# Kernel optimization log

Measured on AMD Instinct MI355X. Metric: run time of the kernel, lower is better.

The kernel has to match this reference:

```python
"""Hybrid chunk-causal streaming-encoder trunk, DEPTH layers over all SEQ positions.

Even layers: parallel head groups of (A) multi-scale causal pooling mixer and (B) short gated
convolution mixer sharing one combined input projection and one output projection.
Odd layers: (C) gated linear attention (GLA, chunked form with a low-rank data-dependent gate).
Every layer: pre-RMSNorm token mixer + residual, pre-RMSNorm gated ConvFFN + residual.
Final RMSNorm.

Inputs: x (BATCH, SEQ, D_MODEL) float32 plus per-layer parameters (stacked by layer type).
Output: (BATCH, SEQ, D_MODEL).
"""
import jax, jax.numpy as jnp
from jax import lax

D_MODEL = 1024
BATCH = 8
SEQ = 4096
DEPTH = 2

CHUNK = 64
N_EVEN = (DEPTH + 1) // 2
N_ODD = DEPTH // 2
EPS = 1e-6

POOL_WINDOWS = (2, 4, 8, 16)
POOL_GROUP = D_MODEL // 8
POOL_WIDTH = POOL_GROUP * len(POOL_WINDOWS)
SC_WIDTH = D_MODEL // 2
CONV_WIDTH = 3
AB_IN = POOL_WIDTH + 3 * SC_WIDTH
AB_OUT = POOL_WIDTH + SC_WIDTH
GLA_HEADS = 4
GLA_DK = D_MODEL // 2
GLA_DV = D_MODEL
GLA_HK = GLA_DK // GLA_HEADS
GLA_HV = GLA_DV // GLA_HEADS
GLA_RANK = 16
GLA_TAU = 16.0
GLA_IN = 2 * GLA_DK + 2 * GLA_DV + GLA_RANK
D_FF = 2816


def rmsnorm(x, g):
    xf = x.astype(jnp.float32)
    y = xf * lax.rsqrt(jnp.mean(xf * xf, axis=-1, keepdims=True) + EPS)
    return (y * g.astype(jnp.float32)).astype(x.dtype)


def causal_dwconv(u, w, b):
    """Depthwise causal conv over positions. u (B,S,C), w (K,C) with w[K-1] on the current frame."""
    k = w.shape[0]
    s = u.shape[1]
    up = jnp.pad(u, ((0, 0), (k - 1, 0), (0, 0)))
    y = b
    for i in range(k):
        y = y + up[:, i:i + s] * w[i]
    return y


def pool_mixer(u, w, b, scale):
    """u (B,S,POOL_WIDTH): group g takes trailing mean over POOL_WINDOWS[g] frames minus the frame,
    then a per-group linear map and a per-channel scale."""
    bsz, s, _ = u.shape
    t = jnp.arange(1, s + 1, dtype=jnp.float32)[None, :, None]
    uf = u.astype(jnp.float32)
    outs = []
    for gi, win in enumerate(POOL_WINDOWS):
        ug = uf[..., gi * POOL_GROUP:(gi + 1) * POOL_GROUP]
        c = jnp.cumsum(ug, axis=1)
        c_lag = jnp.pad(c, ((0, 0), (win, 0), (0, 0)))[:, :s]
        mean = (c - c_lag) / jnp.minimum(t, float(win))
        outs.append(mean - ug)
    p = jnp.stack(outs, axis=2).astype(u.dtype)
    y = jnp.einsum('bsgc,gcd->bsgd', p, w).reshape(bsz, s, POOL_WIDTH) + b
    return y * scale


def gla_mixer(h, w_g2, b_g, norm_g):
    """h (B,S,GLA_IN) from the combined projection. Returns gated, normed GLA output (B,S,GLA_DV)."""
    bsz, s, _ = h.shape
    f32 = jnp.float32
    q, k, v, r, gl = jnp.split(h, [GLA_DK, 2 * GLA_DK, 2 * GLA_DK + GLA_DV, 2 * GLA_DK + 2 * GLA_DV], axis=-1)
    g = jax.nn.log_sigmoid((gl @ w_g2 + b_g).astype(f32)) / GLA_TAU
    n = s // CHUNK

    def heads(t, hd):
        return t.astype(f32).reshape(bsz, n, CHUNK, GLA_HEADS, hd).transpose(0, 3, 1, 2, 4)

    q = heads(q, GLA_HK) * (GLA_HK ** -0.5)
    k = heads(k, GLA_HK)
    v = heads(v, GLA_HV)
    bcum = jnp.cumsum(heads(g, GLA_HK), axis=3)
    b_last = bcum[:, :, :, -1:]
    q_in = q * jnp.exp(bcum)
    k_in = k * jnp.exp(-bcum)
    mask = jnp.tril(jnp.ones((CHUNK, CHUNK), dtype=bool))
    att = jnp.where(mask, jnp.einsum('bhnlk,bhnmk->bhnlm', q_in, k_in), 0.0)
    o_intra = jnp.einsum('bhnlm,bhnmv->bhnlv', att, v)
    kv = jnp.einsum('bhnlk,bhnlv->bhnkv', k * jnp.exp(b_last - bcum), v)
    decay = jnp.exp(b_last[:, :, :, 0])

    def step(state, inp):
        kv_n, d_n = inp
        return d_n[..., None] * state + kv_n, state

    init = jnp.zeros((bsz, GLA_HEADS, GLA_HK, GLA_HV), f32)
    _, states = lax.scan(step, init, (jnp.moveaxis(kv, 2, 0), jnp.moveaxis(decay, 2, 0)))
    states = jnp.moveaxis(states, 0, 2)
    o = o_intra + jnp.einsum('bhnlk,bhnkv->bhnlv', q_in, states)
    o = o.transpose(0, 2, 3, 1, 4).reshape(bsz, s, GLA_HEADS, GLA_HV)
    o = o * lax.rsqrt(jnp.mean(o * o, axis=-1, keepdims=True) + EPS) * norm_g.astype(f32)
    o = o.reshape(bsz, s, GLA_DV) * jax.nn.silu(r.astype(f32))
    return o.astype(h.dtype)


def conv_ffn(h, w_up, conv_w, conv_b, w_down):
    u, v = jnp.split(h @ w_up, 2, axis=-1)
    u = causal_dwconv(u, conv_w, conv_b)
    return (jax.nn.gelu(u, approximate=False) * v) @ w_down


def setup_inputs(seed: int = 0) -> dict:
    key = jax.random.key(seed)
    ks = jax.random.split(key, 24)
    nrm = jax.random.normal
    f = jnp.float32
    return {
        "x": nrm(ks[0], (BATCH, SEQ, D_MODEL), f),
        "mix_norm": 1.0 + 0.02 * nrm(ks[1], (DEPTH, D_MODEL), f),
        "ffn_norm": 1.0 + 0.02 * nrm(ks[2], (DEPTH, D_MODEL), f),
        "ab_w_in": nrm(ks[3], (N_EVEN, D_MODEL, AB_IN), f) * D_MODEL ** -0.5,
        "pool_w": nrm(ks[4], (N_EVEN, len(POOL_WINDOWS), POOL_GROUP, POOL_GROUP), f) * POOL_GROUP ** -0.5,
        "pool_b": 0.02 * nrm(ks[5], (N_EVEN, POOL_WIDTH), f),
        "pool_scale": 1.0 + 0.02 * nrm(ks[6], (N_EVEN, POOL_WIDTH), f),
        "sc_conv_w": nrm(ks[7], (N_EVEN, CONV_WIDTH, SC_WIDTH), f) * CONV_WIDTH ** -0.5,
        "sc_conv_b": 0.02 * nrm(ks[8], (N_EVEN, SC_WIDTH), f),
        "ab_w_out": nrm(ks[9], (N_EVEN, AB_OUT, D_MODEL), f) * AB_OUT ** -0.5,
        "gla_w_in": nrm(ks[10], (N_ODD, D_MODEL, GLA_IN), f) * D_MODEL ** -0.5,
        "gla_w_g2": nrm(ks[11], (N_ODD, GLA_RANK, GLA_DK), f) * GLA_RANK ** -0.5,
        "gla_b_g": 0.1 * nrm(ks[12], (N_ODD, GLA_DK), f),
        "gla_norm": 1.0 + 0.02 * nrm(ks[13], (N_ODD, GLA_HV), f),
        "gla_w_out": nrm(ks[14], (N_ODD, GLA_DV, D_MODEL), f) * GLA_DV ** -0.5,
        "ffn_w_up": nrm(ks[15], (DEPTH, D_MODEL, 2 * D_FF), f) * D_MODEL ** -0.5,
        "ffn_conv_w": nrm(ks[16], (DEPTH, CONV_WIDTH, D_FF), f) * CONV_WIDTH ** -0.5,
        "ffn_conv_b": 0.02 * nrm(ks[17], (DEPTH, D_FF), f),
        "ffn_w_down": nrm(ks[18], (DEPTH, D_FF, D_MODEL), f) * D_FF ** -0.5,
        "final_norm": 1.0 + 0.02 * nrm(ks[19], (D_MODEL,), f),
    }


def reference(x, mix_norm, ffn_norm, ab_w_in, pool_w, pool_b, pool_scale, sc_conv_w, sc_conv_b,
              ab_w_out, gla_w_in, gla_w_g2, gla_b_g, gla_norm, gla_w_out, ffn_w_up, ffn_conv_w,
              ffn_conv_b, ffn_w_down, final_norm):
    for l in range(DEPTH):
        hn = rmsnorm(x, mix_norm[l])
        i = l // 2
        if l % 2 == 0:
            h = hn @ ab_w_in[i]
            pu, sb, sc, sx = jnp.split(h, [POOL_WIDTH, POOL_WIDTH + SC_WIDTH, POOL_WIDTH + 2 * SC_WIDTH], axis=-1)
            ya = pool_mixer(pu, pool_w[i], pool_b[i], pool_scale[i])
            yb = sb * causal_dwconv(sc * sx, sc_conv_w[i], sc_conv_b[i])
            y = jnp.concatenate([ya, yb], axis=-1) @ ab_w_out[i]
        else:
            y = gla_mixer(hn @ gla_w_in[i], gla_w_g2[i], gla_b_g[i], gla_norm[i]) @ gla_w_out[i]
        x = x + y
        x = x + conv_ffn(rmsnorm(x, ffn_norm[l]), ffn_w_up[l], ffn_conv_w[l], ffn_conv_b[l], ffn_w_down[l])
    return rmsnorm(x, final_norm)
```

## Files before the change

kernel.hip:

```cpp
#include <hip/hip_runtime.h>
#include <hip/hip_cooperative_groups.h>
#include <cstdio>
#include <cstdint>
namespace cg = cooperative_groups;
__device__ __forceinline__ int fresh_tid() { int t = threadIdx.x; asm volatile("" : "+v"(t)); return t; }
namespace pg8 {
#define PG8_LAS __attribute__((address_space(3)))
typedef unsigned short bf16_t;
typedef short bf16x8 __attribute__((ext_vector_type(8)));
typedef float f32x4 __attribute__((ext_vector_type(4)));
typedef unsigned u32x4 __attribute__((ext_vector_type(4)));
constexpr int BM = 256, BK = 64, HALF = 128, HTB = HALF * BK * 2  , STAGE_BYTES = 8 * HTB, NXCD = 8, WGM = 8;

__host__ __device__ __forceinline__ int lds_byte(int r, int c) { const int st = (r >> 4) * 2 + (c >> 5), rr = r & 15, cc = c & 31, ob = rr * 64 + cc * 2; return st * 1024 + (ob ^ (((ob >> 9) & 1) << 5)); }
__host__ __device__ __forceinline__ void stage_rc(int b, int& R, int& C) { const int st = b / 1024, sb = b % 1024, swz = sb ^ (((sb >> 9) & 1) << 5); R = (st >> 1) * 16 + swz / 64; C = (st & 1) * 32 + (swz % 64) / 2; }
__host__ __device__ __forceinline__ int perm32(int rho) { const int n = rho >> 4, i = rho & 15; return 8 * (i >> 2) + 4 * n + (i & 3); }

struct Unit { int pm, pn; };
struct Gemm { const bf16_t* A; const bf16_t* Bt; int M, N, K; };

struct StaticOrder {
    int nM, nN, nwg, G, c;
    __host__ __device__ void init(int M, int N, int G_, int c_) { nM = M / BM; nN = N / BM; nwg = nM * nN; G = G_; c = c_; }
    __host__ __device__ bool next(int i, Unit& u) const {
// ... 332 lines not shown
    float tv[32];
#pragma unroll
    for (int i = 0; i < 32; ++i) { const int kk = 2 * i + (lane >> 5); tv[i] = W[(size_t)(k0 + kk) * ldw + n0 + (lane & 31)]; }
#pragma unroll
    for (int i = 0; i < 32; ++i) { const int kk = 2 * i + (lane >> 5); scr[kk * 33 + (lane & 31)] = tv[i] * (g ? g[k0 + kk] : 1.f); }
    LDS_WAIT(); asm volatile("" ::: "memory");
    const int c = lane & 7;
#pragma unroll
    for (int j = 0; j < 4; ++j) { const int n = (lane >> 3) + 8 * j; const LAS float* s = scr + (8 * c) * 33 + n;
        v4u o; o.x = pk2(s[0 * 33], s[1 * 33]); o.y = pk2(s[2 * 33], s[3 * 33]); o.z = pk2(s[4 * 33], s[5 * 33]); o.w = pk2(s[6 * 33], s[7 * 33]);
        *(v4u*)(WT + (size_t)(trow0 + n) * K + k0 + 8 * c) = o; }
    LDS_WAIT(); asm volatile("" ::: "memory");
}

struct Args { const float* in[20]; float* out; unsigned char* ws; };

__device__ __forceinline__ void convert_rows(const float* X, bf16* XS, float* rss, int gw, int ngw, int lane) {
#pragma unroll 2
    for (int m = gw; m < M; m += ngw) {
        const f32x4* xr = (const f32x4*)(X + (size_t)m * D) + lane;
        f32x4 v[4]; float s = 0.f;
#pragma unroll
        for (int j = 0; j < 4; ++j) { v[j] = xr[64 * j]; s += (v[j].x * v[j].x + v[j].y * v[j].y) + (v[j].z * v[j].z + v[j].w * v[j].w); }
        s = wave_sum(s);
        unsigned long long* o8 = (unsigned long long*)(XS + (size_t)m * D) + lane;
#pragma unroll
        for (int j = 0; j < 4; ++j) o8[64 * j] = (unsigned long long)pk2(v[j].x, v[j].y) | ((unsigned long long)pk2(v[j].z, v[j].w) << 32);
        if (lane < 4) rss[(size_t)lane * 32768 + m] = lane == 0 ? s : 0.f;
    }
}
__device__ __forceinline__ void final_norm_rows(const bf16* XS, float* OUT, const float* g, const float* rss, int gw, int ngw, int lane) {
    f32x4 gv[4];
#pragma unroll
    for (int j = 0; j < 4; ++j) gv[j] = ((const f32x4*)g)[lane + 64 * j];
#pragma unroll 4
    for (int m = gw; m < M; m += ngw) {
        const v2u* xr = (const v2u*)(XS + (size_t)m * D) + lane; f32x4* orow = (f32x4*)(OUT + (size_t)m * D) + lane;
        const float rstd = rsqrtf(((rss[m] + rss[32768 + m]) + (rss[65536 + m] + rss[98304 + m])) * (1.f / D) + EPS);
#pragma unroll
        for (int j = 0; j < 4; ++j) { const v2u w = xr[64 * j]; orow[64 * j] = (f32x4){bflo(w.x), bfhi(w.x), bflo(w.y), bfhi(w.y)} * rstd * gv[j]; }
    }
}

__device__ __forceinline__ void unpack8(const v4u w, float (&f)[8]) {
    f[0] = bflo(w.x); f[1] = bfhi(w.x); f[2] = bflo(w.y); f[3] = bfhi(w.y); f[4] = bflo(w.z); f[5] = bfhi(w.z); f[6] = bflo(w.w); f[7] = bfhi(w.w);
}
__device__ __forceinline__ void ab_mixer(const bf16* H, bf16* CAT, const float* pool_b, const float* pool_scale, const float* scw, const float* scb, int wg, int nwg, int tid) {
    const int cv = tid & 127, sub = tid >> 7;
    float pa[8], pb[8], pc[8], pd[8];
    if (cv < 64) {
#pragma unroll
        for (int e = 0; e < 8; ++e) { pa[e] = pool_b[cv * 8 + e]; pb[e] = pool_scale[cv * 8 + e]; pc[e] = 0.f; pd[e] = 0.f; }
    } else {
        const int c = (cv - 64) * 8;
#pragma unroll
        for (int e = 0; e < 8; ++e) { pa[e] = scw[c + e]; pb[e] = scw[512 + c + e]; pc[e] = scw[1024 + c + e]; pd[e] = scb[c + e]; }
    }
    for (int chunk = wg * 4 + sub; chunk < M / 32; chunk += nwg * 4) {
        const int r0 = chunk * 32, t0 = r0 & (SEQ - 1);
        bf16* outp = CAT + (size_t)r0 * D + cv * 8;
        if (cv < 64) {
            const int win = 2 << (cv >> 4);
            const bf16* p = H + (size_t)r0 * NAB + cv * 8;
            float s[8], f[8];
#pragma unroll
            for (int e = 0; e < 8; ++e) s[e] = 0.f;
            if (t0 > 0) for (int i = 1; i < win; ++i) { unpack8(*(const v4u*)(p - (size_t)i * NAB), f);
#pragma unroll
                for (int e = 0; e < 8; ++e) s[e] += f[e]; }
#pragma unroll 4
            for (int jr = 0; jr < 32; ++jr) {
                const int t = t0 + jr; float cur[8], y[8];
                unpack8(*(const v4u*)(p + (size_t)jr * NAB), cur);
                if (jr >= 1 && t >= win) { unpack8(*(const v4u*)(p + (ptrdiff_t)(jr - win) * NAB), f);
#pragma unroll
                    for (int e = 0; e < 8; ++e) s[e] -= f[e]; }
#pragma unroll
                for (int e = 0; e < 8; ++e) s[e] += cur[e];
                const float inv = 1.f / (float)((t + 1) < win ? (t + 1) : win);
#pragma unroll
                for (int e = 0; e < 8; ++e) y[e] = (s[e] * inv - cur[e] + pa[e]) * pb[e];
                v4u o; o.x = pk2(y[0], y[1]); o.y = pk2(y[2], y[3]); o.z = pk2(y[4], y[5]); o.w = pk2(y[6], y[7]);
                *(v4u*)(outp + (size_t)jr * D) = o;
            }
        } else {
            const bf16* p = H + (size_t)r0 * NAB + (cv - 64) * 8;
            float p1[8], p2[8], a[8], b[8];
#pragma unroll
            for (int e = 0; e < 8; ++e) { p1[e] = 0.f; p2[e] = 0.f; }
            if (t0 > 0) { unpack8(*(const v4u*)(p - NAB + 1024), a); unpack8(*(const v4u*)(p - NAB + 1536), b);
#pragma unroll
                for (int e = 0; e < 8; ++e) p1[e] = a[e] * b[e];
                unpack8(*(const v4u*)(p - 2 * NAB + 1024), a); unpack8(*(const v4u*)(p - 2 * NAB + 1536), b);
#pragma unroll
                for (int e = 0; e < 8; ++e) p2[e] = a[e] * b[e]; }
#pragma unroll 4
            for (int jr = 0; jr < 32; ++jr) {
                float sb[8], y[8];
                unpack8(*(const v4u*)(p + (size_t)jr * NAB + 512), sb); unpack8(*(const v4u*)(p + (size_t)jr * NAB + 1024), a); unpack8(*(const v4u*)(p + (size_t)jr * NAB + 1536), b);
#pragma unroll
                for (int e = 0; e < 8; ++e) { const float pr = a[e] * b[e]; y[e] = sb[e] * (pd[e] + pc[e] * pr + pb[e] * p1[e] + pa[e] * p2[e]); p2[e] = p1[e]; p1[e] = pr; }
                v4u o; o.x = pk2(y[0], y[1]); o.y = pk2(y[2], y[3]); o.z = pk2(y[4], y[5]); o.w = pk2(y[6], y[7]);
                *(v4u*)(outp + (size_t)jr * D) = o;
            }
        }
    }
}

__device__ __forceinline__ float gate_log(float z) { return (fminf(z, 0.f) - __logf(1.f + __expf(-fabsf(z)))) * (1.f / 16.f); }
__device__ __forceinline__ void gla_prep(bf16* H, bf16* KDT, float* DEC, const float* b_g, int wg, int nwg, int tid) {
    const int half = tid >> 8, cp = tid & 255, c = 2 * cp;
    const float bg0 = b_g[c], bg1 = b_g[c + 1];
    const float QS = 0.08838834764831845f;
    for (int it = wg * 2 + half; it < BATCH * 64; it += nwg * 2) {
        bf16* base = H + (size_t)it * 64 * NGLA + c;
        unsigned cg[8], cq[8], ck[8], ng[8], nq[8], nk[8];
#pragma unroll
        for (int m = 0; m < 8; ++m) { const bf16* rp = base + (size_t)m * NGLA; cg[m] = *(const unsigned*)(rp + 3072); cq[m] = *(const unsigned*)rp; ck[m] = *(const unsigned*)(rp + 512); }
        float c0 = 0.f, c1 = 0.f;
        for (int g = 0; g < 8; ++g) {
            bf16* gb = base + (size_t)(g * 8) * NGLA;
            if (g < 7) {
#pragma unroll
                for (int m = 0; m < 8; ++m) { const bf16* rp = gb + (size_t)(8 + m) * NGLA; ng[m] = *(const unsigned*)(rp + 3072); nq[m] = *(const unsigned*)rp; nk[m] = *(const unsigned*)(rp + 512); }
            }
#pragma unroll
            for (int m = 0; m < 8; ++m) { bf16* rp = gb + (size_t)m * NGLA;
                c0 += gate_log(bflo(cg[m]) + bg0); c1 += gate_log(bfhi(cg[m]) + bg1);
                const float d0 = bflo(ck[m]) * __expf(-c0), d1 = bfhi(ck[m]) * __expf(-c1);
                *(unsigned*)rp = pk2(bflo(cq[m]) * QS * __expf(c0), bfhi(cq[m]) * QS * __expf(c1));
                *(unsigned*)(rp + 512) = pk2(d0, d1);
            }
#pragma unroll
            for (int m = 0; m < 8; ++m) { cg[m] = ng[m]; cq[m] = nq[m]; ck[m] = nk[m]; }
        }
        *(f32x2*)(DEC + (size_t)it * 512 + c) = (f32x2){__expf(c0), __expf(c1)};
    }
}

constexpr int QP = 136, VP = 40;
constexpr int L_Q = 0, L_K = L_Q + 64 * QP * 2, L_V = L_K + 64 * QP * 2, L_ST = L_V + 64 * VP * 2, L_SCAN_END = L_ST + 2 * 32 * QP * 2;
static_assert(L_SCAN_END <= XCH_OFF, "scan LDS");
typedef short v4i16_t __attribute__((ext_vector_type(4)));
__device__ __forceinline__ bf16x8 ldfrag(const LAS unsigned char* p) { return *(const LAS bf16x8*)p; }
__device__ __forceinline__ v4i16_t ldtr(const LAS unsigned char* img, int pitch, int row0, int col0, int l16) {
    return __builtin_amdgcn_ds_read_tr16_b64_v4i16((LAS v4i16_t*)(img + (row0 + (l16 >> 2)) * pitch + (col0 + 4 * (l16 & 3)) * 2)); }
__device__ __forceinline__ bf16x8 cat8(v4i16_t a, v4i16_t b) { return __builtin_shufflevector(a, b, 0, 1, 2, 3, 4, 5, 6, 7); }
__device__ __forceinline__ void gla_scan(LAS unsigned char* lds, const bf16* H, const float* DEC, bf16* O, int wg, int nwg, int tid) {
    const int wave = __builtin_amdgcn_readfirstlane(tid >> 6), lane = tid & 63, l16 = lane & 15, lq = lane >> 4;
    for (int item = wg; item < 256; item += nwg) {
        const int x = item & 7, j = item >> 3, bh = x * 4 + (j >> 3), vs = j & 7, b = bh >> 2, h = bh & 3;
        __syncthreads();
        for (int i = tid; i < 2 * 32 * QP / 2; i += NTHR) ((LAS unsigned*)(lds + L_ST))[i] = 0u;
        f32x4 S[2] = {(f32x4){0.f, 0.f, 0.f, 0.f}, (f32x4){0.f, 0.f, 0.f, 0.f}};
        const int r0 = tid >> 4, c16 = tid & 15, mv = (tid & 255) >> 2, c8v = tid & 3;
        const bf16* pq = H + ((size_t)b * SEQ + r0) * NGLA + h * 128 + c16 * 8;
        const bf16* pv = H + ((size_t)b * SEQ + mv) * NGLA + 1024 + h * 256 + vs * 32 + c8v * 8;
        const float* pdec = DEC + ((size_t)(b * 64)) * 512 + h * 128 + 16 * wave + 4 * lq;
        v4u rq0 = *(const v4u*)pq, rq1 = *(const v4u*)(pq + (size_t)32 * NGLA), rk0 = *(const v4u*)(pq + 512), rk1 = *(const v4u*)(pq + (size_t)32 * NGLA + 512);
        v4u rv = *(const v4u*)pv;
        f32x4 rdec = *(const f32x4*)pdec;
        for (int n = 0; n < 64; ++n) {
            const size_t row0 = (size_t)b * SEQ + n * 64;
            *(LAS v4u*)(lds + L_Q + (r0 * QP + c16 * 8) * 2) = rq0; *(LAS v4u*)(lds + L_Q + ((r0 + 32) * QP + c16 * 8) * 2) = rq1;
            *(LAS v4u*)(lds + L_K + (r0 * QP + c16 * 8) * 2) = rk0; *(LAS v4u*)(lds + L_K + ((r0 + 32) * QP + c16 * 8) * 2) = rk1;
            if (tid < 256) *(LAS v4u*)(lds + L_V + (mv * VP + c8v * 8) * 2) = rv;
            const f32x4 dec = rdec;
            __syncthreads();
            if (n + 1 < 64) {
                pq += (size_t)64 * NGLA; pv += (size_t)64 * NGLA; pdec += 512;
                rq0 = *(const v4u*)pq; rq1 = *(const v4u*)(pq + (size_t)32 * NGLA); rk0 = *(const v4u*)(pq + 512); rk1 = *(const v4u*)(pq + (size_t)32 * NGLA + 512);
                rv = *(const v4u*)pv; rdec = *(const f32x4*)pdec;
            }
            { const int qi = wave >> 1, jv = wave & 1; f32x4 o = (f32x4){0.f, 0.f, 0.f, 0.f};
#pragma unroll
              for (int t = 0; t < 2; ++t) if (2 * t <= qi) {
                  f32x4 a0 = (f32x4){0.f, 0.f, 0.f, 0.f}, a1 = a0;
#pragma unroll
                  for (int kk = 0; kk < 4; ++kk) a0 = __builtin_amdgcn_mfma_f32_16x16x32_bf16(ldfrag(lds + L_K + ((32 * t + l16) * QP + kk * 32 + lq * 8) * 2), ldfrag(lds + L_Q + ((16 * qi + l16) * QP + kk * 32 + lq * 8) * 2), a0, 0, 0, 0);
                  if (2 * t == qi) {
#pragma unroll
                      for (int ii = 0; ii < 4; ++ii) if (4 * lq + ii > l16) a0[ii] = 0.f; }
                  if (2 * t + 1 <= qi) {
#pragma unroll
                      for (int kk = 0; kk < 4; ++kk) a1 = __builtin_amdgcn_mfma_f32_16x16x32_bf16(ldfrag(lds + L_K + ((32 * t + 16 + l16) * QP + kk * 32 + lq * 8) * 2), ldfrag(lds + L_Q + ((16 * qi + l16) * QP + kk * 32 + lq * 8) * 2), a1, 0, 0, 0);
                      if (2 * t + 1 == qi) {
#pragma unroll
                          for (int ii = 0; ii < 4; ++ii) if (4 * lq + ii > l16) a1[ii] = 0.f; } }
                  const v4u bw = (v4u){pk2(a0[0], a0[1]), pk2(a0[2], a0[3]), pk2(a1[0], a1[1]), pk2(a1[2], a1[3])};
                  const bf16x8 aw = cat8(ldtr(lds + L_V, VP * 2, 32 * t + 4 * lq, 16 * jv, l16), ldtr(lds + L_V, VP * 2, 32 * t + 16 + 4 * lq, 16 * jv, l16));
                  o = __builtin_amdgcn_mfma_f32_16x16x32_bf16(aw, __builtin_bit_cast(bf16x8, bw), o, 0, 0, 0); }
#pragma unroll
              for (int kk = 0; kk < 4; ++kk) o = __builtin_amdgcn_mfma_f32_16x16x32_bf16(ldfrag(lds + L_ST + ((n & 1) * 32 * QP + (16 * jv + l16) * QP + kk * 32 + lq * 8) * 2), ldfrag(lds + L_Q + ((16 * qi + l16) * QP + kk * 32 + lq * 8) * 2), o, 0, 0, 0);
              *(v2u*)(O + (row0 + 16 * qi + l16) * D + h * 256 + vs * 32 + 16 * jv + 4 * lq) = (v2u){pk2(o[0], o[1]), pk2(o[2], o[3])}; }
#pragma unroll
            for (int kk = 0; kk < 2; ++kk) {
                const bf16x8 ka = cat8(ldtr(lds + L_K, QP * 2, 32 * kk + 8 * lq, 16 * wave, l16), ldtr(lds + L_K, QP * 2, 32 * kk + 8 * lq + 4, 16 * wave, l16));
#pragma unroll
                for (int jv = 0; jv < 2; ++jv) { const bf16x8 vb = cat8(ldtr(lds + L_V, VP * 2, 32 * kk + 8 * lq, 16 * jv, l16), ldtr(lds + L_V, VP * 2, 32 * kk + 8 * lq + 4, 16 * jv, l16));
                    S[jv] = __builtin_amdgcn_mfma_f32_16x16x32_bf16(ka, vb, S[jv], 0, 0, 0); } }
#pragma unroll
            for (int jv = 0; jv < 2; ++jv) { S[jv] = S[jv] * dec;
                *(LAS v2u*)(lds + L_ST + (((n + 1) & 1) * 32 * QP + (16 * jv + l16) * QP + 16 * wave + 4 * lq) * 2) = (v2u){pk2(S[jv][0], S[jv][1]), pk2(S[jv][2], S[jv][3])}; }
            __syncthreads();
        }
    }
}
__device__ __forceinline__ void gla_post(const bf16* O, const bf16* H, bf16* CAT, const float* gnorm, int gw, int ngw, int lane) {
    const int hs = lane >> 5, cl = (lane & 31) * 8;
    float gn[8];
#pragma unroll
    for (int e = 0; e < 8; ++e) gn[e] = gnorm[cl + e];
#pragma unroll 2
    for (int m = gw; m < M; m += ngw) {
        v4u ow[2], rw[2];
#pragma unroll
        for (int p = 0; p < 2; ++p) { ow[p] = *(const v4u*)(O + (size_t)m * D + (hs + 2 * p) * 256 + cl); rw[p] = *(const v4u*)(H + (size_t)m * NGLA + 2048 + (hs + 2 * p) * 256 + cl); }
#pragma unroll
        for (int p = 0; p < 2; ++p) { float o[8], r[8], y[8]; unpack8(ow[p], o); unpack8(rw[p], r);
            float ss = 0.f;
#pragma unroll
            for (int e = 0; e < 8; ++e) ss += o[e] * o[e];
#pragma unroll
            for (int sh = 1; sh < 32; sh <<= 1) ss += __shfl_xor(ss, sh);
            const float rs = rsqrtf(ss * (1.f / 256.f) + EPS);
#pragma unroll
            for (int e = 0; e < 8; ++e) y[e] = o[e] * rs * gn[e] * (r[e] / (1.f + __expf(-r[e])));
            *(v4u*)(CAT + (size_t)m * D + (hs + 2 * p) * 256 + cl) = (v4u){pk2(y[0], y[1]), pk2(y[2], y[3]), pk2(y[4], y[5]), pk2(y[6], y[7])}; }
    }
}

#define XB_TMO      128
#define XB_XCNT(j)  (256  + 64 * (j))
#define XB_XSUB(j)  (1280 + 64 * (j))
#define XB_XGEN(j)  (2304 + 64 * (j))
#define XB_TOP      3328
#define XB_TOPGEN   3392
#define XCD_BAR_WORDS 3456
#define XB_SPIN_CAP (1u << 18)

__device__ __forceinline__ unsigned xb_ld(unsigned* p)              { return __hip_atomic_load(p, __ATOMIC_RELAXED, __HIP_MEMORY_SCOPE_AGENT); }
__device__ __forceinline__ unsigned xb_add(unsigned* p, unsigned v) { return __hip_atomic_fetch_add(p, v, __ATOMIC_RELAXED, __HIP_MEMORY_SCOPE_AGENT); }
__device__ __forceinline__ unsigned xb_xcc_id() { return (unsigned)__builtin_amdgcn_s_getreg((3 << 11) | 20) & 0xFu; }
#define XB_SPIN(cond, bar) do { unsigned _sp = 0; while (cond) { __builtin_amdgcn_s_sleep(1); \
    if ((++_sp & 255u) == 0u) { if (xb_ld(&(bar)[XB_TMO])) break; if (_sp > XB_SPIN_CAP) { atomicAdd(&(bar)[XB_TMO], 1u); break; } } } } while (0)

struct XcdBarrier {
    unsigned* bar; unsigned x;
    volatile LAS unsigned* st;
};

__device__ __forceinline__ XcdBarrier xcd_barrier_post(unsigned* bar, volatile LAS unsigned* st) {
    XcdBarrier b; b.bar = bar; b.x = xb_xcc_id(); b.st = st;
    if (threadIdx.x == 0) (void)xb_add(&bar[XB_XCNT(b.x)], 1u);
    return b;
}
__device__ __forceinline__ void xcd_barrier_complete(unsigned* bar, unsigned x, unsigned& nloc, unsigned& nx) {
    const unsigned G = gridDim.x * gridDim.y * gridDim.z;
    unsigned sum, cnt, mine, sp = 0u;
    for (;;) {
        sum = 0u; cnt = 0u; mine = 0u;
#pragma unroll
        for (unsigned j = 0; j < 16; ++j) { const unsigned c = xb_ld(&bar[XB_XCNT(j)]); sum += c; cnt += (c > 0u) ? 1u : 0u; mine = (j == x) ? c : mine; }
        if (sum == G) break;
        __builtin_amdgcn_s_sleep(1);
        if ((++sp & 255u) == 0u) { if (xb_ld(&bar[XB_TMO])) break; if (sp > XB_SPIN_CAP) { atomicAdd(&bar[XB_TMO], 1u); break; } }
    }
    nloc = mine > 0u ? mine : 1u; nx = cnt > 0u ? cnt : 1u;
}

__device__ __forceinline__ void xcd_barrier(const XcdBarrier& b) {
    asm volatile("s_waitcnt vmcnt(0)" ::: "memory");
    __syncthreads();
    if (threadIdx.x == 0) {
        unsigned* bar = b.bar;
        __builtin_amdgcn_s_waitcnt(0);
        unsigned nloc = b.st[0], nx = b.st[1];
        if (nloc == 0u) { xcd_barrier_complete(bar, b.x, nloc, nx); b.st[0] = nloc; b.st[1] = nx; }
        const unsigned old = xb_add(&bar[XB_XSUB(b.x)], 1u);
        const unsigned gen = old / nloc;
        if (old + 1u == (gen + 1u) * nloc) {
            __builtin_amdgcn_fence(__ATOMIC_RELEASE, "agent");
            asm volatile("s_waitcnt vmcnt(0)" ::: "memory");
            const unsigned og = xb_add(&bar[XB_TOP], 1u);
            const unsigned tg = og / nx;
            if (og + 1u == (tg + 1u) * nx) xb_add(&bar[XB_TOPGEN], 1u);
            else XB_SPIN(xb_ld(&bar[XB_TOPGEN]) == tg, bar);
            __builtin_amdgcn_fence(__ATOMIC_ACQUIRE, "agent");
            xb_add(&bar[XB_XGEN(b.x)], 1u);
            asm volatile("s_waitcnt vmcnt(0)" ::: "memory");
        } else {
            XB_SPIN(xb_ld(&bar[XB_XGEN(b.x)]) == gen, bar);
            __builtin_amdgcn_fence(__ATOMIC_ACQUIRE, "agent");
            asm volatile("s_waitcnt vmcnt(0)" ::: "memory");
        }
    }
    __syncthreads();
}

#define GRID_SYNC() do { XcdBarrier b_; b_.bar = (unsigned*)(GAS unsigned*)karg(21); b_.x = xb_xcc_id(); b_.st = (volatile LAS unsigned*)(lds + MISC_OFF); xcd_barrier(b_); } while (0)
constexpr int MISC_OFF = XCH_OFF + 8192;
#define GAS __attribute__((address_space(1)))
typedef const __attribute__((address_space(4))) unsigned long long* kaptr_t;
__device__ __forceinline__ unsigned long long karg(int k) { kaptr_t p = (kaptr_t)__builtin_amdgcn_kernarg_segment_ptr(); asm volatile("" : "+s"(p)); return p[k]; }
#define INF(k) ((const float*)(const GAS float*)karg(k))
#define XOUT() ((float*)(GAS float*)karg(20))
#define WSB(off) ((bf16*)(GAS bf16*)(karg(21) + (off)))
#define WSF(off) ((float*)(GAS float*)(karg(21) + (off)))
#define RSSP(i) WSF(60 * MiB + (size_t)(i) * 524288)
__global__ void __launch_bounds__(NTHR, 2) fwd_megakernel(Args args) {
    extern __shared__ __attribute__((aligned(16))) unsigned char lds_raw[];
    cg::grid_group grid = cg::this_grid();
    LAS unsigned char* lds = (LAS unsigned char*)lds_raw;
    { const int tid = threadIdx.x; if (tid < 2) ((LAS unsigned*)(lds + MISC_OFF))[tid] = 0u; }
    __syncthreads();
    grid.sync();
    (void)xcd_barrier_post((unsigned*)(GAS unsigned*)karg(21), (volatile LAS unsigned*)(lds + MISC_OFF));
    (void)args;
#define WAVE_IDS() const int tid_ = fresh_tid(), lane = tid_ & 63, wave = __builtin_amdgcn_readfirstlane(tid_ >> 6), G = gridDim.x, wg = blockIdx.x, gw = wg * NWAVES + wave, ngw = G * NWAVES

    {
        WAVE_IDS();
        LAS float* scr = (LAS float*)(lds + wave * 16384);
        constexpr int I_ABIN = 16 * 48, I_ABOUT = 16 * 32, I_GLAIN = 16 * 96, I_GLAOUT = 16 * 32, I_UP = 16 * 176, I_DN = 44 * 32;
        constexpr int NITEMS = I_ABIN + I_ABOUT + I_GLAIN + I_GLAOUT + 2 * I_UP + 2 * I_DN;
        for (int it = gw; it < NITEMS; it += ngw) {
            int r = it;
            if (r < I_ABIN) { const int kb = r / 48, nb = r % 48; transpose_item(INF(3), NAB, D, WSB(WS_WABIN), kb * 64, 512 + nb * 32, 512 + nb * 32, scr, lane, INF(1)); continue; } r -= I_ABIN;
            if (r < I_ABOUT) { const int kb = r / 32, nb = r % 32; transpose_item(INF(9), D, D, WSB(WS_WABOUT), kb * 64, nb * 32, nb * 32, scr, lane); continue; } r -= I_ABOUT;
            if (r < I_GLAIN) { const int kb = r / 96, nb = r % 96; transpose_item(INF(10), GLA_SRC_N, D, WSB(WS_WGLAIN), kb * 64, nb * 32, nb * 32, scr, lane, INF(1) + D); continue; } r -= I_GLAIN;
            if (r < I_GLAOUT) { const int kb = r / 32, nb = r % 32; transpose_item(INF(14), D, D, WSB(WS_WGLAOUT), kb * 64, nb * 32, nb * 32, scr, lane); continue; } r -= I_GLAOUT;
            if (r < 2 * I_UP) { const int l = r / I_UP, q = r % I_UP, kb = q / 176, nb = q % 176, n0 = nb * 32, isv = n0 >= FFD, ch = isv ? n0 - FFD : n0;
                transpose_item(INF(15) + (size_t)l * D * NUP, NUP, D, WSB(WS_WUP) + (size_t)l * NUP * D, kb * 64, n0, (ch >> 7) * 256 + isv * 128 + (ch & 127), scr, lane, INF(2) + (size_t)l * D); continue; } r -= 2 * I_UP;
            { const int l = r / I_DN, q = r % I_DN, kb = q / 32, nb = q % 32;
                transpose_item(INF(18) + (size_t)l * FFD * D, D, FFD, WSB(WS_WDN) + (size_t)l * D * FFD, kb * 64, nb * 32, nb * 32, scr, lane); }
        }
        { const float* abin = INF(3); const float* poolw = INF(4); const float* glain = INF(10); const float* wg2 = INF(11); const float* mn1 = INF(1) + D; const float* mn0 = INF(1); bf16* W_ABIN = WSB(WS_WABIN); bf16* W_GLAIN = WSB(WS_WGLAIN);
        for (int idx = wg * NTHR + tid_; idx < 256 * 512; idx += G * NTHR) {
            const int k4 = idx >> 9, n = idx & 511, g = n >> 7, nn = n & 127;
            const float* wi = abin + (size_t)(4 * k4) * NAB + g * 128; const float* pw = poolw + (size_t)g * 128 * 128 + nn;
            float s0 = 0.f, s1 = 0.f, s2 = 0.f, s3 = 0.f;
#pragma unroll 8
            for (int c = 0; c < 128; ++c) { const float w = pw[c * 128]; s0 += wi[c] * w; s1 += wi[NAB + c] * w; s2 += wi[2 * NAB + c] * w; s3 += wi[3 * NAB + c] * w; }
            { const f32x4 m0 = *(const f32x4*)(mn0 + 4 * k4); *(v2u*)(W_ABIN + (size_t)n * D + 4 * k4) = (v2u){pk2(s0 * m0[0], s1 * m0[1]), pk2(s2 * m0[2], s3 * m0[3])}; }
            const float* gi = glain + (size_t)(4 * k4) * GLA_SRC_N + 3072; const float* g2 = wg2 + n;
            float t0 = 0.f, t1 = 0.f, t2 = 0.f, t3 = 0.f;
#pragma unroll
            for (int r = 0; r < 16; ++r) { const float w = g2[r * 512]; t0 += gi[r] * w; t1 += gi[GLA_SRC_N + r] * w; t2 += gi[2 * GLA_SRC_N + r] * w; t3 += gi[3 * GLA_SRC_N + r] * w; }
            const f32x4 mg = *(const f32x4*)(mn1 + 4 * k4);
            *(v2u*)(W_GLAIN + (size_t)(3072 + n) * D + 4 * k4) = (v2u){pk2(t0 * mg[0], t1 * mg[1]), pk2(t2 * mg[2], t3 * mg[3])};
        } }
        convert_rows(INF(0), WSB(WS_XS), RSSP(4), gw, ngw, lane);
    }
    GRID_SYNC();

    for (int l = 0; l < 2; ++l) {
// ... 74 lines not shown
```

Baseline: 1.845 ms.

## Specialize GLA scan waves into output waves and state-update waves

Splits the eight waves of the GLA chunk scan into two roles. Waves 0-3 compute the intra-chunk attention and state readout for one 16-row query block across both value halves, loading their Q fragments once and reusing them. Waves 4-7 each update two K row-blocks of the recurrent state. Previously every wave did both jobs. The aim is to reuse Q fragments and remove the serial dependence within each wave, at the cost of an uneven load: the causal output work is triangular, so the output waves carry unequal amounts of work, which can raise the time spent at each barrier.

```diff
diff --git a/kernel.hip b/kernel.hip
--- a/kernel.hip
+++ b/kernel.hip
@@ -508,56 +508,76 @@
         const int x = item & 7, j = item >> 3, bh = x * 4 + (j >> 3), vs = j & 7, b = bh >> 2, h = bh & 3;
         __syncthreads();
         for (int i = tid; i < 2 * 32 * QP / 2; i += NTHR) ((LAS unsigned*)(lds + L_ST))[i] = 0u;
-        f32x4 S[2] = {(f32x4){0.f, 0.f, 0.f, 0.f}, (f32x4){0.f, 0.f, 0.f, 0.f}};
+        f32x4 S[2][2];
+#pragma unroll
+        for (int bq = 0; bq < 2; ++bq)
+#pragma unroll
+            for (int jv = 0; jv < 2; ++jv) S[bq][jv] = (f32x4){0.f, 0.f, 0.f, 0.f};
+        const int hb = (wave & 3) * 2;
         const int r0 = tid >> 4, c16 = tid & 15, mv = (tid & 255) >> 2, c8v = tid & 3;
         const bf16* pq = H + ((size_t)b * SEQ + r0) * NGLA + h * 128 + c16 * 8;
         const bf16* pv = H + ((size_t)b * SEQ + mv) * NGLA + 1024 + h * 256 + vs * 32 + c8v * 8;
-        const float* pdec = DEC + ((size_t)(b * 64)) * 512 + h * 128 + 16 * wave + 4 * lq;
+        const float* pdec = DEC + ((size_t)(b * 64)) * 512 + h * 128 + 16 * hb + 4 * lq;
         v4u rq0 = *(const v4u*)pq, rq1 = *(const v4u*)(pq + (size_t)32 * NGLA), rk0 = *(const v4u*)(pq + 512), rk1 = *(const v4u*)(pq + (size_t)32 * NGLA + 512);
         v4u rv = *(const v4u*)pv;
-        f32x4 rdec = *(const f32x4*)pdec;
+        f32x4 rdec0 = *(const f32x4*)pdec, rdec1 = *(const f32x4*)(pdec + 16);
         for (int n = 0; n < 64; ++n) {
             const size_t row0 = (size_t)b * SEQ + n * 64;
             *(LAS v4u*)(lds + L_Q + (r0 * QP + c16 * 8) * 2) = rq0; *(LAS v4u*)(lds + L_Q + ((r0 + 32) * QP + c16 * 8) * 2) = rq1;
             *(LAS v4u*)(lds + L_K + (r0 * QP + c16 * 8) * 2) = rk0; *(LAS v4u*)(lds + L_K + ((r0 + 32) * QP + c16 * 8) * 2) = rk1;
             if (tid < 256) *(LAS v4u*)(lds + L_V + (mv * VP + c8v * 8) * 2) = rv;
-            const f32x4 dec = rdec;
+            const f32x4 dec0 = rdec0, dec1 = rdec1;
             __syncthreads();
             if (n + 1 < 64) {
                 pq += (size_t)64 * NGLA; pv += (size_t)64 * NGLA; pdec += 512;
                 rq0 = *(const v4u*)pq; rq1 = *(const v4u*)(pq + (size_t)32 * NGLA); rk0 = *(const v4u*)(pq + 512); rk1 = *(const v4u*)(pq + (size_t)32 * NGLA + 512);
-                rv = *(const v4u*)pv; rdec = *(const f32x4*)pdec;
+                rv = *(const v4u*)pv; rdec0 = *(const f32x4*)pdec; rdec1 = *(const f32x4*)(pdec + 16);
             }
-            { const int qi = wave >> 1, jv = wave & 1; f32x4 o = (f32x4){0.f, 0.f, 0.f, 0.f};
-#pragma unroll
-              for (int t = 0; t < 2; ++t) if (2 * t <= qi) {
-                  f32x4 a0 = (f32x4){0.f, 0.f, 0.f, 0.f}, a1 = a0;
-#pragma unroll
-                  for (int kk = 0; kk < 4; ++kk) a0 = __builtin_amdgcn_mfma_f32_16x16x32_bf16(ldfrag(lds + L_K + ((32 * t + l16) * QP + kk * 32 + lq * 8) * 2), ldfrag(lds + L_Q + ((16 * qi + l16) * QP + kk * 32 + lq * 8) * 2), a0, 0, 0, 0);
-                  if (2 * t == qi) {
-#pragma unroll
-                      for (int ii = 0; ii < 4; ++ii) if (4 * lq + ii > l16) a0[ii] = 0.f; }
-                  if (2 * t + 1 <= qi) {
-#pragma unroll
-                      for (int kk = 0; kk < 4; ++kk) a1 = __builtin_amdgcn_mfma_f32_16x16x32_bf16(ldfrag(lds + L_K + ((32 * t + 16 + l16) * QP + kk * 32 + lq * 8) * 2), ldfrag(lds + L_Q + ((16 * qi + l16) * QP + kk * 32 + lq * 8) * 2), a1, 0, 0, 0);
-                      if (2 * t + 1 == qi) {
-#pragma unroll
-                          for (int ii = 0; ii < 4; ++ii) if (4 * lq + ii > l16) a1[ii] = 0.f; } }
-                  const v4u bw = (v4u){pk2(a0[0], a0[1]), pk2(a0[2], a0[3]), pk2(a1[0], a1[1]), pk2(a1[2], a1[3])};
-                  const bf16x8 aw = cat8(ldtr(lds + L_V, VP * 2, 32 * t + 4 * lq, 16 * jv, l16), ldtr(lds + L_V, VP * 2, 32 * t + 16 + 4 * lq, 16 * jv, l16));
-                  o = __builtin_amdgcn_mfma_f32_16x16x32_bf16(aw, __builtin_bit_cast(bf16x8, bw), o, 0, 0, 0); }
-#pragma unroll
-              for (int kk = 0; kk < 4; ++kk) o = __builtin_amdgcn_mfma_f32_16x16x32_bf16(ldfrag(lds + L_ST + ((n & 1) * 32 * QP + (16 * jv + l16) * QP + kk * 32 + lq * 8) * 2), ldfrag(lds + L_Q + ((16 * qi + l16) * QP + kk * 32 + lq * 8) * 2), o, 0, 0, 0);
-              *(v2u*)(O + (row0 + 16 * qi + l16) * D + h * 256 + vs * 32 + 16 * jv + 4 * lq) = (v2u){pk2(o[0], o[1]), pk2(o[2], o[3])}; }
-#pragma unroll
-            for (int kk = 0; kk < 2; ++kk) {
-                const bf16x8 ka = cat8(ldtr(lds + L_K, QP * 2, 32 * kk + 8 * lq, 16 * wave, l16), ldtr(lds + L_K, QP * 2, 32 * kk + 8 * lq + 4, 16 * wave, l16));
-#pragma unroll
-                for (int jv = 0; jv < 2; ++jv) { const bf16x8 vb = cat8(ldtr(lds + L_V, VP * 2, 32 * kk + 8 * lq, 16 * jv, l16), ldtr(lds + L_V, VP * 2, 32 * kk + 8 * lq + 4, 16 * jv, l16));
-                    S[jv] = __builtin_amdgcn_mfma_f32_16x16x32_bf16(ka, vb, S[jv], 0, 0, 0); } }
-#pragma unroll
-            for (int jv = 0; jv < 2; ++jv) { S[jv] = S[jv] * dec;
-                *(LAS v2u*)(lds + L_ST + (((n + 1) & 1) * 32 * QP + (16 * jv + l16) * QP + 16 * wave + 4 * lq) * 2) = (v2u){pk2(S[jv][0], S[jv][1]), pk2(S[jv][2], S[jv][3])}; }
+            if (wave < 4) {
+                const int qi = wave; f32x4 o[2] = {(f32x4){0.f, 0.f, 0.f, 0.f}, (f32x4){0.f, 0.f, 0.f, 0.f}};
+                bf16x8 qf[4];
+#pragma unroll
+                for (int kk = 0; kk < 4; ++kk) qf[kk] = ldfrag(lds + L_Q + ((16 * qi + l16) * QP + kk * 32 + lq * 8) * 2);
+#pragma unroll
+                for (int t = 0; t < 2; ++t) if (2 * t <= qi) {
+                    f32x4 a0 = (f32x4){0.f, 0.f, 0.f, 0.f}, a1 = a0;
+#pragma unroll
+                    for (int kk = 0; kk < 4; ++kk) a0 = __builtin_amdgcn_mfma_f32_16x16x32_bf16(ldfrag(lds + L_K + ((32 * t + l16) * QP + kk * 32 + lq * 8) * 2), qf[kk], a0, 0, 0, 0);
+                    if (2 * t == qi) {
+#pragma unroll
+                        for (int ii = 0; ii < 4; ++ii) if (4 * lq + ii > l16) a0[ii] = 0.f; }
+                    if (2 * t + 1 <= qi) {
+#pragma unroll
+                        for (int kk = 0; kk < 4; ++kk) a1 = __builtin_amdgcn_mfma_f32_16x16x32_bf16(ldfrag(lds + L_K + ((32 * t + 16 + l16) * QP + kk * 32 + lq * 8) * 2), qf[kk], a1, 0, 0, 0);
+                        if (2 * t + 1 == qi) {
+#pragma unroll
+                            for (int ii = 0; ii < 4; ++ii) if (4 * lq + ii > l16) a1[ii] = 0.f; } }
+                    const v4u bw = (v4u){pk2(a0[0], a0[1]), pk2(a0[2], a0[3]), pk2(a1[0], a1[1]), pk2(a1[2], a1[3])};
+#pragma unroll
+                    for (int jv = 0; jv < 2; ++jv) {
+                        const bf16x8 aw = cat8(ldtr(lds + L_V, VP * 2, 32 * t + 4 * lq, 16 * jv, l16), ldtr(lds + L_V, VP * 2, 32 * t + 16 + 4 * lq, 16 * jv, l16));
+                        o[jv] = __builtin_amdgcn_mfma_f32_16x16x32_bf16(aw, __builtin_bit_cast(bf16x8, bw), o[jv], 0, 0, 0); } }
+#pragma unroll
+                for (int jv = 0; jv < 2; ++jv) {
+#pragma unroll
+                    for (int kk = 0; kk < 4; ++kk) o[jv] = __builtin_amdgcn_mfma_f32_16x16x32_bf16(ldfrag(lds + L_ST + ((n & 1) * 32 * QP + (16 * jv + l16) * QP + kk * 32 + lq * 8) * 2), qf[kk], o[jv], 0, 0, 0);
+                    *(v2u*)(O + (row0 + 16 * qi + l16) * D + h * 256 + vs * 32 + 16 * jv + 4 * lq) = (v2u){pk2(o[jv][0], o[jv][1]), pk2(o[jv][2], o[jv][3])}; }
+            } else {
+#pragma unroll
+                for (int kk = 0; kk < 2; ++kk) {
+                    bf16x8 vb[2];
+#pragma unroll
+                    for (int jv = 0; jv < 2; ++jv) vb[jv] = cat8(ldtr(lds + L_V, VP * 2, 32 * kk + 8 * lq, 16 * jv, l16), ldtr(lds + L_V, VP * 2, 32 * kk + 8 * lq + 4, 16 * jv, l16));
+#pragma unroll
+                    for (int bq = 0; bq < 2; ++bq) { const bf16x8 ka = cat8(ldtr(lds + L_K, QP * 2, 32 * kk + 8 * lq, 16 * (hb + bq), l16), ldtr(lds + L_K, QP * 2, 32 * kk + 8 * lq + 4, 16 * (hb + bq), l16));
+#pragma unroll
+                        for (int jv = 0; jv < 2; ++jv) S[bq][jv] = __builtin_amdgcn_mfma_f32_16x16x32_bf16(ka, vb[jv], S[bq][jv], 0, 0, 0); } }
+#pragma unroll
+                for (int bq = 0; bq < 2; ++bq)
+#pragma unroll
+                    for (int jv = 0; jv < 2; ++jv) { S[bq][jv] = S[bq][jv] * (bq ? dec1 : dec0);
+                        *(LAS v2u*)(lds + L_ST + (((n + 1) & 1) * 32 * QP + (16 * jv + l16) * QP + 16 * (hb + bq) + 4 * lq) * 2) = (v2u){pk2(S[bq][jv][0], S[bq][jv][1]), pk2(S[bq][jv][2], S[bq][jv][3])}; }
+            }
             __syncthreads();
         }
     }
```

After: 1.830 ms. Within noise of the previous version (-0.8%).
